# Performance work log

Hardware: AMD Instinct MI355X
Metric: run time of the kernel (lower is better)

## Reference

```python
"""Hybrid decoder trunk: DEPTH post-norm (DeepNorm) layers, each = macaron half-step SwiGLU FFN ->
parallel gated hybrid token mixer (stick-breaking attention | chunked causal spatial-gating MLP |
causal multi-scale pooling | Conformer convolution module) -> macaron half-step SwiGLU FFN.

Input  x: (BATCH, SEQ, D_MODEL) float32. Output: (BATCH, SEQ, D_MODEL).
All per-layer parameters are stacked along a leading DEPTH axis (nothing is shared across layers).
"""
import jax, jax.numpy as jnp
from jax import lax

D_MODEL = 1024
BATCH = 8
SEQ = 4096
DEPTH = 2

N_BRANCH = 4
BRANCH_W = D_MODEL // 4
HEAD_DIM = 64
SB_HEADS = BRANCH_W // HEAD_DIM
SB_BLOCK = 128
SG_CHUNK = 128
SG_GROUPS = 4
SG_GD = BRANCH_W // SG_GROUPS
POOL_WINDOWS = (2, 4, 8, 16)
POOL_GD = BRANCH_W // len(POOL_WINDOWS)
CONV_W = 31
D_FF = 2816
LN_EPS = 1e-5
DN_ALPHA = (2.0 * DEPTH) ** 0.25
DN_BETA = (8.0 * DEPTH) ** -0.25

A_Q0, A_K0, A_V0 = 0, BRANCH_W, 2 * BRANCH_W
B0 = 3 * BRANCH_W
C0 = B0 + 2 * BRANCH_W
D0 = C0 + BRANCH_W
IN_COLS = D0 + 2 * BRANCH_W


def layer_norm(x, g, b):
    xf = x.astype(jnp.float32)
    mu = jnp.mean(xf, axis=-1, keepdims=True)
    var = jnp.mean(jnp.square(xf - mu), axis=-1, keepdims=True)
    y = (xf - mu) * lax.rsqrt(var + LN_EPS) * g.astype(jnp.float32) + b.astype(jnp.float32)
    return y.astype(x.dtype)


def swiglu_ffn(x, w_in, w_out):
    a, u = jnp.split(x @ w_in, 2, axis=-1)
    return (jax.nn.silu(a) * u) @ w_out


def stick_breaking_attention(q, k, v):
    """q,k,v: (B,S,H,Dh). A[t,s] = sigmoid(z_ts) * prod_{s<j<t} (1 - sigmoid(z_tj)), s < t."""
    S = q.shape[1]
    scale = HEAD_DIM ** -0.5
    outs = []
    for i in range(S // SB_BLOCK):
        q0 = i * SB_BLOCK
        kend = q0 + SB_BLOCK
        qb = q[:, q0:kend]
        kb = k[:, :kend]
        vb = v[:, :kend]
        z = jnp.einsum('bqhd,bkhd->bhqk', qb, kb).astype(jnp.float32) * scale
        t_pos = q0 + jnp.arange(SB_BLOCK)[:, None]
        s_pos = jnp.arange(kend)[None, :]
        causal = s_pos < t_pos
        log_keep = jnp.where(causal, jax.nn.log_sigmoid(-z), 0.0)
        after = lax.cumsum(log_keep, axis=3, reverse=True) - log_keep
        w = jnp.where(causal, jnp.exp(jax.nn.log_sigmoid(z) + after), 0.0)
        outs.append(jnp.einsum('bhqk,bkhd->bqhd', w.astype(vb.dtype), vb))
    return jnp.concatenate(outs, axis=1)


def chunked_spatial_gating(uv, ln_g, ln_b, w_s, b_s):
    """uv: (B,S,2*BRANCH_W) after GELU. out = u * (W_s v + b) inside 128-chunks, causal per chunk."""
    B, S, _ = uv.shape
    u, v = jnp.split(uv, 2, axis=-1)
    v = layer_norm(v, ln_g, ln_b)
    vc = v.reshape(B, S // SG_CHUNK, SG_CHUNK, SG_GROUPS, SG_GD)
    mask = jnp.tril(jnp.ones((SG_CHUNK, SG_CHUNK), dtype=bool))
    ws = jnp.where(mask, w_s, jnp.zeros_like(w_s))
    mixed = jnp.einsum('gts,bcsgd->bctgd', ws, vc) + jnp.transpose(b_s)[None, None, :, :, None]
    return u * mixed.reshape(B, S, BRANCH_W)


def multiscale_pool(p, w_grp, scale):
    """p: (B,S,BRANCH_W). Group g: trailing mean over POOL_WINDOWS[g] positions minus the token."""
    B, S, _ = p.shape
    pf = p.astype(jnp.float32).reshape(B, S, len(POOL_WINDOWS), POOL_GD)
    cs = jnp.cumsum(pf, axis=1)
    pos = jnp.arange(S, dtype=jnp.float32)
    outs = []
    for gi, win in enumerate(POOL_WINDOWS):
        c = cs[:, :, gi]
        prev = jnp.pad(c, ((0, 0), (win, 0), (0, 0)))[:, :S]
        cnt = jnp.minimum(pos + 1.0, float(win))[None, :, None]
        outs.append((c - prev) / cnt - pf[:, :, gi])
    pooled = jnp.stack(outs, axis=2).astype(p.dtype)
    y = jnp.einsum('bsgc,gcd->bsgd', pooled, w_grp).reshape(B, S, BRANCH_W)
    return y * scale


def conformer_conv(h, w_dw, b_dw, ln_g, ln_b):
    """h: (B,S,2*BRANCH_W) pointwise projection output -> GLU -> causal depthwise conv -> LN -> swish."""
    a, g = jnp.split(h, 2, axis=-1)
    y = a * jax.nn.sigmoid(g)
    y = lax.conv_general_dilated(
        y, w_dw[:, None, :], window_strides=(1,), padding=[(CONV_W - 1, 0)],
        dimension_numbers=('NWC', 'WIO', 'NWC'), feature_group_count=BRANCH_W) + b_dw
    y = layer_norm(y, ln_g, ln_b)
    return jax.nn.silu(y)


def hybrid_mixer(x, w_in, gate_w, gate_b, branch_w, out_w, sg_ln_g, sg_ln_b, sg_w, sg_b,
                 pool_w, pool_scale, conv_w, conv_b, conv_ln_g, conv_ln_b):
    B, S, _ = x.shape
    h = x @ w_in
    q = h[..., A_Q0:A_K0].reshape(B, S, SB_HEADS, HEAD_DIM)
    k = h[..., A_K0:A_V0].reshape(B, S, SB_HEADS, HEAD_DIM)
    v = h[..., A_V0:B0].reshape(B, S, SB_HEADS, HEAD_DIM)
    y_a = stick_breaking_attention(q, k, v).reshape(B, S, BRANCH_W)
    y_b = chunked_spatial_gating(jax.nn.gelu(h[..., B0:C0]), sg_ln_g, sg_ln_b, sg_w, sg_b)
    y_c = multiscale_pool(h[..., C0:D0], pool_w, pool_scale)
    y_d = conformer_conv(h[..., D0:IN_COLS], conv_w, conv_b, conv_ln_g, conv_ln_b)
    merged = jnp.zeros_like(x)
    for n, y in enumerate((y_a, y_b, y_c, y_d)):
        gate = jax.nn.sigmoid(x @ gate_w[n] + gate_b[n])
        merged = merged + gate * (y @ branch_w[n])
    return merged @ out_w


def setup_inputs(seed: int = 0) -> dict:
    key = jax.random.key(seed)
    ks = jax.random.split(key, 24)
    f32 = jnp.float32
    L, D, BW = DEPTH, D_MODEL, BRANCH_W
    nrm = lambda k, shape, s: jax.random.normal(k, shape, f32) * s
    return {
        "x": jax.random.normal(ks[0], (BATCH, SEQ, D), f32),
        "ln_g": 1.0 + nrm(ks[1], (L, 3, D), 0.02),
        "ln_b": nrm(ks[2], (L, 3, D), 0.02),
        "ffn_w_in": nrm(ks[3], (L, 2, D, 2 * D_FF), D ** -0.5),
        "ffn_w_out": nrm(ks[4], (L, 2, D_FF, D), DN_BETA * D_FF ** -0.5),
        "mix_w_in": nrm(ks[5], (L, D, IN_COLS), D ** -0.5),
        "gate_w": nrm(ks[6], (L, N_BRANCH, D, D), D ** -0.5),
        "gate_b": nrm(ks[7], (L, N_BRANCH, D), 0.02),
        "branch_w": nrm(ks[8], (L, N_BRANCH, BW, D), BW ** -0.5),
        "out_w": nrm(ks[9], (L, D, D), DN_BETA * D ** -0.5),
        "sg_ln_g": 1.0 + nrm(ks[10], (L, BW), 0.02),
        "sg_ln_b": nrm(ks[11], (L, BW), 0.02),
        "sg_w": nrm(ks[12], (L, SG_GROUPS, SG_CHUNK, SG_CHUNK), SG_CHUNK ** -0.5),
        "sg_b": 1.0 + nrm(ks[13], (L, SG_GROUPS, SG_CHUNK), 0.02),
        "pool_w": nrm(ks[14], (L, len(POOL_WINDOWS), POOL_GD, POOL_GD), POOL_GD ** -0.5),
        "pool_scale": 1.0 + nrm(ks[15], (L, BW), 0.02),
        "conv_w": nrm(ks[16], (L, CONV_W, BW), CONV_W ** -0.5),
        "conv_b": nrm(ks[17], (L, BW), 0.02),
        "conv_ln_g": 1.0 + nrm(ks[18], (L, BW), 0.02),
        "conv_ln_b": nrm(ks[19], (L, BW), 0.02),
    }


def reference(x, ln_g, ln_b, ffn_w_in, ffn_w_out, mix_w_in, gate_w, gate_b, branch_w, out_w,
              sg_ln_g, sg_ln_b, sg_w, sg_b, pool_w, pool_scale, conv_w, conv_b, conv_ln_g, conv_ln_b):
    for l in range(DEPTH):
        x = layer_norm(DN_ALPHA * x + 0.5 * swiglu_ffn(x, ffn_w_in[l, 0], ffn_w_out[l, 0]),
                       ln_g[l, 0], ln_b[l, 0])
        m = hybrid_mixer(x, mix_w_in[l], gate_w[l], gate_b[l], branch_w[l], out_w[l],
                         sg_ln_g[l], sg_ln_b[l], sg_w[l], sg_b[l], pool_w[l], pool_scale[l],
                         conv_w[l], conv_b[l], conv_ln_g[l], conv_ln_b[l])
        x = layer_norm(DN_ALPHA * x + m, ln_g[l, 1], ln_b[l, 1])
        x = layer_norm(DN_ALPHA * x + 0.5 * swiglu_ffn(x, ffn_w_in[l, 1], ffn_w_out[l, 1]),
                       ln_g[l, 2], ln_b[l, 2])
    return x
```

## Files before the change

### kernel.hip

```cpp
#include <hip/hip_runtime.h>
#include <hip/hip_cooperative_groups.h>
#include <cstdio>
#include <cstdint>
namespace cg = cooperative_groups;

#define PROBE_TM 0
#define PROBE_N 2
#ifndef MK_MULTI_LAUNCH
#define MK_MULTI_LAUNCH 0
#endif

constexpr int BATCH = 8, SEQ = 4096, DM = 1024, MTOK = BATCH * SEQ, FF = 2816, BW = 256, INC = 2048, DEPTH = 2;
constexpr float LN_EPS = 1e-5f;
constexpr float DN_ALPHA = 1.41421356237f;
constexpr float LOG2E = 1.4426950408889634f;

#define LAS __attribute__((address_space(3)))
typedef unsigned short bf16_t;
typedef short bf16x8 __attribute__((ext_vector_type(8)));
typedef float f32x4 __attribute__((ext_vector_type(4)));
typedef float f32x16 __attribute__((ext_vector_type(16)));
typedef unsigned u32x4 __attribute__((ext_vector_type(4)));
typedef unsigned u32x2 __attribute__((ext_vector_type(2)));
typedef float f32x2 __attribute__((ext_vector_type(2)));
// ... 112 lines not shown
            const int row0 = u.pm * BM + wr * 64 + fr, col0 = u.pn * BM + wc * 32 + 8 * fq;
#pragma unroll
            for (int ai = 0; ai < 2; ++ai)
#pragma unroll
                for (int m = 0; m < 4; ++m) { bf16_t* rowp = O + (size_t)(row0 + ai * HALF + m * 16) * 4096 + col0;
#pragma unroll
                    for (int bj = 0; bj < 2; ++bj) { const f32x4 v0 = acc[ai][bj][m][0], v1 = acc[ai][bj][m][1]; u32x4 w; w.x = cvt_pk_bf16(v0[0], v0[1]); w.y = cvt_pk_bf16(v0[2], v0[3]); w.z = cvt_pk_bf16(v1[0], v1[1]); w.w = cvt_pk_bf16(v1[2], v1[3]);
                        *(u32x4*)(rowp + bj * HALF) = w; } }
        } else if (kind == 3) {
            bf16_t* SB = (bf16_t*)p0;
            const int row0 = u.pm * BM + wr * 64 + fr, cl0 = wc * 32 + 8 * fq;
            if (u.pn >= 6) {
                bf16_t* CGB = SB + (size_t)6 * MTOK * BW;
#pragma unroll
                for (int ai = 0; ai < 2; ++ai)
#pragma unroll
                    for (int m = 0; m < 4; ++m) {
                        bf16_t* rowp = CGB + (size_t)(row0 + ai * HALF + m * 16) * BW + (u.pn - 6) * 128 + cl0;
                        const f32x4 a0 = acc[ai][0][m][0], a1 = acc[ai][0][m][1], g0 = acc[ai][1][m][0], g1 = acc[ai][1][m][1];
                        const f32x4 y0 = a0 * sigmoid4(g0), y1 = a1 * sigmoid4(g1);
                        u32x4 w; w.x = cvt_pk_bf16(y0[0], y0[1]); w.y = cvt_pk_bf16(y0[2], y0[3]); w.z = cvt_pk_bf16(y1[0], y1[1]); w.w = cvt_pk_bf16(y1[2], y1[3]);
                        *(u32x4*)rowp = w;
                    }
            } else if (u.pn == 2 || u.pn == 4) {
                bf16_t* VT = SB + (size_t)u.pn * MTOK * BW;
                const bool act = (u.pn == 4);
#pragma unroll
                for (int ai = 0; ai < 2; ++ai)
#pragma unroll
                    for (int m = 0; m < 4; ++m) {
                        const int row = row0 + ai * HALF + m * 16, b = row >> 12, s = row & (SEQ - 1);
#pragma unroll
                        for (int bj = 0; bj < 2; ++bj) {
                            const int cl = bj * HALF + cl0;
                            f32x4 v0 = acc[ai][bj][m][0], v1 = acc[ai][bj][m][1];
                            if (act) {
                                v0 = gelu_tanh4(v0); v1 = gelu_tanh4(v1);
                                bf16_t* p = VT + ((size_t)(b * 4 + (cl >> 6)) * 64 + (cl & 63)) * SEQ + s;
                                p[0 * SEQ] = f2bf(v0[0]); p[1 * SEQ] = f2bf(v0[1]); p[2 * SEQ] = f2bf(v0[2]); p[3 * SEQ] = f2bf(v0[3]);
                                p[4 * SEQ] = f2bf(v1[0]); p[5 * SEQ] = f2bf(v1[1]); p[6 * SEQ] = f2bf(v1[2]); p[7 * SEQ] = f2bf(v1[3]);
                            } else {
                                const int ks = s & 31, rr = ks & 15, hh = (rr & 7) >> 2, ee = (rr & 3) + ((rr >> 3) << 2), d = cl & 63;
                                bf16_t* p = VT + (((((size_t)(b * 4 + (cl >> 6)) * (SEQ / 32) + (s >> 5)) * 2 + (ks >> 4)) * 2 + (d >> 5)) * 64 + (d & 31) + 32 * hh) * 8 + ee;
                                p[0 * 8] = f2bf(v0[0]); p[1 * 8] = f2bf(v0[1]); p[2 * 8] = f2bf(v0[2]); p[3 * 8] = f2bf(v0[3]);
                                p[4 * 8] = f2bf(v1[0]); p[5 * 8] = f2bf(v1[1]); p[6 * 8] = f2bf(v1[2]); p[7 * 8] = f2bf(v1[3]);
                            }
                        }
                    }
            } else if (u.pn == 1) {
                bf16_t* KF = SB + (size_t)MTOK * BW;
#pragma unroll
                for (int ai = 0; ai < 2; ++ai)
#pragma unroll
                    for (int m = 0; m < 4; ++m) {
                        const int row = row0 + ai * HALF + m * 16, b = row >> 12, s = row & (SEQ - 1);
#pragma unroll
                        for (int bj = 0; bj < 2; ++bj) {
                            const int cl = bj * HALF + cl0, d = cl & 63;
                            const f32x4 v0 = acc[ai][bj][m][0], v1 = acc[ai][bj][m][1];
                            u32x4 w; w.x = cvt_pk_bf16(v0[0], v0[1]); w.y = cvt_pk_bf16(v0[2], v0[3]); w.z = cvt_pk_bf16(v1[0], v1[1]); w.w = cvt_pk_bf16(v1[2], v1[3]);
                            *(u32x4*)(KF + ((((size_t)(b * 4 + (cl >> 6)) * (SEQ / 32) + (s >> 5)) * 4 + (d >> 4)) * 64 + (s & 31) + 32 * ((d >> 3) & 1)) * 8) = w;
                        }
                    }
            } else {
                bf16_t* O = SB + (size_t)u.pn * MTOK * BW;
                const float sc = u.pn == 0 ? 0.125f * LOG2E : 1.f;
                const bool act = (u.pn == 3);
#pragma unroll
                for (int ai = 0; ai < 2; ++ai)
#pragma unroll
                    for (int m = 0; m < 4; ++m) { bf16_t* rowp = O + (size_t)(row0 + ai * HALF + m * 16) * BW + cl0;
#pragma unroll
                        for (int bj = 0; bj < 2; ++bj) { f32x4 v0 = acc[ai][bj][m][0] * sc, v1 = acc[ai][bj][m][1] * sc;
                            if (act) {
                                v0 = gelu_tanh4(v0); v1 = gelu_tanh4(v1); }
                            u32x4 w; w.x = cvt_pk_bf16(v0[0], v0[1]); w.y = cvt_pk_bf16(v0[2], v0[3]); w.z = cvt_pk_bf16(v1[0], v1[1]); w.w = cvt_pk_bf16(v1[2], v1[3]);
                            *(u32x4*)(rowp + bj * HALF) = w; } }
            }
        } else {
            const bf16_t* P = (const bf16_t*)p0; const float* gate_b = (const float*)p1; bf16_t* MG = (bf16_t*)p2;
            const int mc = u.pn * 64 + wc * 16 + 4 * fq;
            f32x4 gb[4];
#pragma unroll
            for (int n = 0; n < 4; ++n) gb[n] = *(const f32x4*)(gate_b + n * DM + mc) * (-LOG2E);
#pragma unroll
            for (int ai = 0; ai < 2; ++ai) {
                u32x2 pw[1][4][4];
#pragma unroll
                for (int m = 0; m < 4; ++m) { const size_t row = (size_t)(u.pm * BM + ai * HALF + wr * 64 + m * 16 + fr);
#pragma unroll
                    for (int gn = 0; gn < 4; ++gn) pw[0][m][gn] = *(const u32x2*)(P + row * 4096 + gn * DM + mc); }
                asm volatile("" ::: "memory");
#pragma unroll
                for (int m = 0; m < 4; ++m) {
                    const size_t row = (size_t)(u.pm * BM + ai * HALF + wr * 64 + m * 16 + fr);
                    f32x4 sum = {0.f, 0.f, 0.f, 0.f};
#pragma unroll
                    for (int bj = 0; bj < 2; ++bj)
#pragma unroll
                        for (int n = 0; n < 2; ++n) {
                            const int gn = 2 * bj + n;
                            const u32x2 w2 = pw[0][m][gn];
                            const f32x4 pv = {bf_lo(w2.x), bf_hi(w2.x), bf_lo(w2.y), bf_hi(w2.y)};
                            const f32x4 t = acc[ai][bj][m][n] * (-LOG2E) + gb[gn];
                            f32x4 e; e[0] = __builtin_amdgcn_exp2f(t[0]); e[1] = __builtin_amdgcn_exp2f(t[1]); e[2] = __builtin_amdgcn_exp2f(t[2]); e[3] = __builtin_amdgcn_exp2f(t[3]);
                            const f32x4 d = e + 1.0f;
                            f32x4 r; r[0] = __builtin_amdgcn_rcpf(d[0]); r[1] = __builtin_amdgcn_rcpf(d[1]); r[2] = __builtin_amdgcn_rcpf(d[2]); r[3] = __builtin_amdgcn_rcpf(d[3]);
                            sum += r * pv;
                        }
                    u32x2 w; w.x = cvt_pk_bf16(sum[0], sum[1]); w.y = cvt_pk_bf16(sum[2], sum[3]);
                    *(u32x2*)(MG + row * DM + mc) = w;
                }
                asm volatile("" ::: "memory");
            }
        }
    }
};

__device__ __forceinline__ void glds_s(const char* gbase, unsigned voff, unsigned lds_dst) {
    unsigned keep;
    asm volatile("s_mov_b32 %0, m0\n\ts_mov_b32 m0, %3\n\ts_nop 2\n\tglobal_load_lds_dwordx4 %1, %2\n\ts_mov_b32 m0, %0" : "=&s"(keep) : "v"(voff), "s"(gbase), "s"(lds_dst) : "memory");
}
template <class Epi, class Sched>
__device__ __forceinline__ void gemm_phase(LAS unsigned char* lds, const Gemm g, const Sched& S, const Epi& E, const int tid) {
    const int wid = __builtin_amdgcn_readfirstlane(tid >> 6), lane = tid & 63, wr = wid >> 2, wc = wid & 3, fr = lane & 15, fq = lane >> 4;
    const int K = g.K, nt = K / BK;
    unsigned voffA, voffB;
    { int R, C; stage_rc(tid * 16, R, C); const int Rb = E.perm() ? ((R & ~31) + perm32(R & 31)) : R; voffA = (unsigned)(R * K + C) * 2u; voffB = (unsigned)(Rb * K + C) * 2u; }
    const size_t rstep = (size_t)64 * K * 2;
    const size_t kstep = (size_t)(BK * 2);
    const size_t hstep = (size_t)HALF * K * 2, tstep = 2 * hstep;
    const unsigned ldsb = (unsigned)(uintptr_t)lds + (unsigned)wid * 1024u;
    const int aoff = lds_byte(wr * 64 + fr, fq * 8), boff = lds_byte(wc * 32 + fr, fq * 8);
#define PG8_SA(b, h) (((b) * 2 + (h)) * HTB)
#define PG8_SB(b, h) ((4 + (b) * 2 + (h)) * HTB)
#define PG8_STAGE(bufoff, gbase, voff) do { glds_s((const char*)(gbase), (voff), ldsb + (bufoff)); glds_s((const char*)(gbase) + rstep, (voff), ldsb + (bufoff) + 8192u); } while (0)
#define PG8_LDA(dst, b, h) do { _Pragma("unroll") for (int m = 0; m < 4; ++m) _Pragma("unroll") for (int k = 0; k < 2; ++k) dst[m][k] = *(const LAS bf16x8*)(lds + PG8_SA(b, h) + aoff + m * 2048 + k * 1024); } while (0)
#define PG8_LDB(dst, b, h) do { _Pragma("unroll") for (int n = 0; n < 2; ++n) _Pragma("unroll") for (int k = 0; k < 2; ++k) dst[n][k] = *(const LAS bf16x8*)(lds + PG8_SB(b, h) + boff + n * 2048 + k * 1024); } while (0)
#define PG8_MMA(ai, bj, At, Bt) do { __builtin_amdgcn_s_setprio(1); _Pragma("unroll") for (int m = 0; m < 4; ++m) _Pragma("unroll") for (int n = 0; n < 2; ++n) _Pragma("unroll") for (int k = 0; k < 2; ++k) \
        acc[ai][bj][m][n] = __builtin_amdgcn_mfma_f32_16x16x32_bf16(Bt[n][k], At[m][k], acc[ai][bj][m][n], 0, 0, 0); __builtin_amdgcn_s_setprio(0); } while (0)
#define PG8_WAIT_V(n) asm volatile("s_waitcnt vmcnt(" #n ")" ::: "memory")
#define PG8_WAIT_L(n) asm volatile("s_waitcnt lgkmcnt(" #n ")" ::: "memory")
#define PG8_BAR __builtin_amdgcn_s_barrier()
#define PG8_SCHED __builtin_amdgcn_sched_barrier(0)
    Unit cur, nxt; int ui = 0;
    if (!S.next(0, cur)) return;
    Acc acc;
#pragma unroll
    for (int a = 0; a < 2; ++a)
#pragma unroll
        for (int b = 0; b < 2; ++b)
#pragma unroll
            for (int m = 0; m < 4; ++m)
#pragma unroll
                for (int n = 0; n < 2; ++n) acc[a][b][m][n] = (f32x4){0.f, 0.f, 0.f, 0.f};
    bf16x8 At[4][2], B0[2][2], B1[2][2];
    const char* cA = (const char*)g.A + (size_t)cur.pm * tstep + cur.ao; const char* cB = (const char*)g.Bt + (size_t)cur.pn * tstep;
    PG8_STAGE(PG8_SB(0, 0), cB, voffB); PG8_STAGE(PG8_SB(0, 1), cB + hstep, voffB); PG8_STAGE(PG8_SA(0, 0), cA, voffA); PG8_STAGE(PG8_SA(0, 1), cA + hstep, voffA);
    if (wr == 1) PG8_BAR;
    PG8_WAIT_V(2); PG8_BAR;
    PG8_STAGE(PG8_SB(1, 0), cB + kstep, voffB); PG8_STAGE(PG8_SA(1, 0), cA + kstep, voffA); PG8_STAGE(PG8_SB(1, 1), cB + hstep + kstep, voffB);
    PG8_WAIT_V(6); PG8_BAR;
    for (;;) {
        const bool has_next = S.next(ui + 1, nxt);
        const char* nA = has_next ? (const char*)g.A + (size_t)nxt.pm * tstep + nxt.ao : cA; const char* nB = has_next ? (const char*)g.Bt + (size_t)nxt.pn * tstep : cB;
        for (int t = 0; t < nt; t += 2) {
            const bool last = (t == nt - 2);
            const char* a1 = cA + (size_t)(t + 1) * kstep;
            const char* a2 = last ? nA : cA + (size_t)(t + 2) * kstep; const char* b2 = last ? nB : cB + (size_t)(t + 2) * kstep;
            const char* a3 = a2 + kstep; const char* b3 = b2 + kstep;
            const bool relax = (t == 0) && (ui > 0);
            PG8_LDB(B0, 0, 0); PG8_LDB(B1, 0, 1); PG8_SCHED; PG8_LDA(At, 0, 0); if (!relax) PG8_STAGE(PG8_SA(1, 1), a1 + hstep, voffA);
            if (relax) PG8_WAIT_V(16); else PG8_WAIT_V(8);
            PG8_WAIT_L(0); PG8_BAR; PG8_MMA(0, 0, At, B0); PG8_MMA(0, 1, At, B1); PG8_BAR; PG8_SCHED;
            PG8_LDA(At, 0, 1); PG8_STAGE(PG8_SB(0, 0), b2, voffB); PG8_STAGE(PG8_SB(0, 1), b2 + hstep, voffB); PG8_STAGE(PG8_SA(0, 0), a2, voffA);
            if (relax) PG8_WAIT_V(16); else PG8_WAIT_V(8);
            PG8_WAIT_L(0); PG8_BAR; PG8_MMA(1, 0, At, B0); PG8_MMA(1, 1, At, B1); PG8_BAR; PG8_SCHED;
            PG8_LDB(B0, 1, 0); PG8_LDB(B1, 1, 1); PG8_SCHED; PG8_LDA(At, 1, 0); PG8_STAGE(PG8_SA(0, 1), a2 + hstep, voffA);
            if (relax) PG8_WAIT_V(16); else PG8_WAIT_V(8);
            PG8_WAIT_L(0); PG8_BAR; PG8_MMA(0, 0, At, B0); PG8_MMA(0, 1, At, B1); PG8_BAR; PG8_SCHED;
            PG8_LDA(At, 1, 1); PG8_STAGE(PG8_SB(1, 0), b3, voffB); PG8_STAGE(PG8_SB(1, 1), b3 + hstep, voffB); PG8_STAGE(PG8_SA(1, 0), a3, voffA);
            PG8_WAIT_V(8); PG8_WAIT_L(0); PG8_BAR; PG8_MMA(1, 0, At, B0); PG8_MMA(1, 1, At, B1); PG8_BAR; PG8_SCHED;
        }
        if (wr == 0) PG8_BAR;
        if (has_next) PG8_STAGE(PG8_SA(1, 1), nA + kstep + hstep, voffA);
        E(acc, cur, wr, wc, fr, fq);
        if (!has_next) break;
#pragma unroll
        for (int a = 0; a < 2; ++a)
#pragma unroll
            for (int b = 0; b < 2; ++b)
#pragma unroll
                for (int m = 0; m < 4; ++m)
#pragma unroll
                    for (int n = 0; n < 2; ++n) acc[a][b][m][n] = (f32x4){0.f, 0.f, 0.f, 0.f};
        cur = nxt; cA = nA; cB = nB; ++ui;
        if (wr == 1) PG8_BAR;
    }
    PG8_WAIT_V(0);
    PG8_BAR;
#undef PG8_SA
#undef PG8_SB
#undef PG8_STAGE
#undef PG8_LDA
#undef PG8_LDB
#undef PG8_MMA
#undef PG8_WAIT_V
#undef PG8_WAIT_L
#undef PG8_BAR
#undef PG8_SCHED
}
}

constexpr size_t MiB = 1u << 20;
constexpr size_t WS_W = 1 * MiB;
constexpr size_t WL_UP0 = 0, WL_UP1 = 11534336, WL_DN0 = 23068672, WL_DN1 = 28835840, WL_IN = 34603008, WL_GATE = 38797312, WL_BR = 47185920, WL_OUT = 49283072, WL_SIZE = 51380224;
constexpr size_t WS_XB = 100 * MiB;
constexpr size_t WS_H = 164 * MiB;
constexpr size_t WS_YC = 164 * MiB;
constexpr size_t WS_QB = 228 * MiB, WS_KB = 244 * MiB, WS_VT = 260 * MiB, WS_UB = 276 * MiB, WS_V2B = 292 * MiB, WS_PLB = 308 * MiB, WS_CGB = 324 * MiB;
constexpr size_t WS_P = 256 * MiB;
constexpr size_t WS_YLAST = 384 * MiB;
constexpr size_t WS_END = 512 * MiB;
static_assert(WS_W + 2 * WL_SIZE <= WS_XB && WS_H + (size_t)MTOK * FF * 2 <= 340 * MiB && WS_CGB + 16 * MiB <= 340 * MiB, "ws map");

constexpr int RING_BYTES = 131072, LDS_BYTES = 147456, MISC_OFF = RING_BYTES + 320;
constexpr size_t WS_STATS = 128 * 1024;
constexpr size_t WS_LNP = 768 * 1024;
constexpr size_t WS_POOLWT = 400 * 1024;
constexpr size_t WS_SGW = 512 * 1024;
constexpr size_t WS_CTL = 0, CTL_ZERO_BYTES = 65536; constexpr int CW_BAR = 4096;

__device__ __forceinline__ int dst_row(int mode, int n, int aux) {
    if (mode == 0) return n + aux;
    if (mode == 1) { const int isup = n >= FF ? 1 : 0, j = isup ? n - FF : n; return 256 * (j >> 7) + 128 * isup + (j & 127); }
    if (mode == 2) { if (n < 1536) return n; const int c = (n - 1536) & 255, isg = (n - 1536) >> 8; return 256 * (6 + (c >> 7)) + 128 * isg + (c & 127); }
    { const int pn = n >> 6, wc = (n >> 4) & 3, rest = n & 15; return 256 * pn + 128 * (aux >> 1) + 32 * wc + 16 * (aux & 1) + rest; }
}
__device__ __forceinline__ void transpose_item(const float* W, int K, int N, bf16_t* WT, int mode, int aux, LAS float* scr, int item, int lane) {
    const int nblk = N / 32, kb = item / nblk, nb = item % nblk, k0 = 64 * kb, n0 = 32 * nb;
#pragma unroll 8
    for (int i = 0; i < 32; ++i) { const int kk = 2 * i + (lane >> 5); scr[kk * 33 + (lane & 31)] = W[(size_t)(k0 + kk) * N + n0 + (lane & 31)]; }
    asm volatile("s_waitcnt lgkmcnt(0)" ::: "memory");
    const int c = lane & 7;
#pragma unroll
    for (int j = 0; j < 4; ++j) { const int n = (lane >> 3) + 8 * j; const LAS float* s = scr + (8 * c) * 33 + n;
        u32x4 o; o.x = cvt_pk_bf16(s[0 * 33], s[1 * 33]); o.y = cvt_pk_bf16(s[2 * 33], s[3 * 33]); o.z = cvt_pk_bf16(s[4 * 33], s[5 * 33]); o.w = cvt_pk_bf16(s[6 * 33], s[7 * 33]);
        *(u32x4*)(WT + (size_t)dst_row(mode, n0 + n, aux) * K + k0 + 8 * c) = o; }
    asm volatile("s_waitcnt lgkmcnt(0)" ::: "memory");
}

__device__ __forceinline__ void ln_pass(const float* YF, float* OUT, const bf16_t* YB, bf16_t* XB, float* stats, const float* g, const float* b, bool final, int gw, int NGW, int lane) {
    if (final) {
        f32x4 gg[4], bb[4];
#pragma unroll
        for (int j = 0; j < 4; ++j) { gg[j] = ((const f32x4*)g)[lane + 64 * j]; bb[j] = ((const f32x4*)b)[lane + 64 * j]; }
        for (int m = gw; m < MTOK; m += NGW) {
            const f32x4* xr = (const f32x4*)(YF + (size_t)m * DM) + lane; f32x4* orow = (f32x4*)(OUT + (size_t)m * DM) + lane;
            f32x4 v[4]; float s = 0.f;
#pragma unroll
            for (int j = 0; j < 4; ++j) { v[j] = xr[64 * j]; s += (v[j].x + v[j].y) + (v[j].z + v[j].w); }
            const float mean = wave_sum(s) * (1.f / DM); float s2 = 0.f;
#pragma unroll
            for (int j = 0; j < 4; ++j) { v[j] = v[j] - mean; s2 += (v[j].x * v[j].x + v[j].y * v[j].y) + (v[j].z * v[j].z + v[j].w * v[j].w); }
            const float rstd = 1.f / sqrtf(wave_sum(s2) * (1.f / DM) + ln_eps_s());
#pragma unroll
            for (int j = 0; j < 4; ++j) orow[64 * j] = v[j] * rstd * gg[j] + bb[j];
        }
    } else {
        f32x4 gg[4], bb[4];
#pragma unroll
        for (int j = 0; j < 2; ++j) { gg[2 * j] = ((const f32x4*)g)[128 * j + 2 * lane]; gg[2 * j + 1] = ((const f32x4*)g)[128 * j + 2 * lane + 1]; bb[2 * j] = ((const f32x4*)b)[128 * j + 2 * lane]; bb[2 * j + 1] = ((const f32x4*)b)[128 * j + 2 * lane + 1]; }
        for (int m = gw; m < MTOK; m += NGW) {
            const u32x4* xr = (const u32x4*)(YB + (size_t)m * DM) + lane; u32x4* orow = (u32x4*)(XB + (size_t)m * DM) + lane;
            const u32x4 r0 = xr[0], r1 = xr[64];
            f32x4 v[4] = {{bf_lo(r0.x), bf_hi(r0.x), bf_lo(r0.y), bf_hi(r0.y)}, {bf_lo(r0.z), bf_hi(r0.z), bf_lo(r0.w), bf_hi(r0.w)},
                          {bf_lo(r1.x), bf_hi(r1.x), bf_lo(r1.y), bf_hi(r1.y)}, {bf_lo(r1.z), bf_hi(r1.z), bf_lo(r1.w), bf_hi(r1.w)}};
            float s = 0.f;
#pragma unroll
            for (int j = 0; j < 4; ++j) s += (v[j].x + v[j].y) + (v[j].z + v[j].w);
            const float mean = wave_sum(s) * (1.f / DM); float s2 = 0.f;
#pragma unroll
            for (int j = 0; j < 4; ++j) { v[j] = v[j] - mean; s2 += (v[j].x * v[j].x + v[j].y * v[j].y) + (v[j].z * v[j].z + v[j].w * v[j].w); }
            const float rstd = 1.f / sqrtf(wave_sum(s2) * (1.f / DM) + ln_eps_s());
            f32x4 o[4];
#pragma unroll
            for (int j = 0; j < 4; ++j) o[j] = v[j] * rstd * gg[j] + bb[j];
            u32x4 w0, w1;
            w0.x = cvt_pk_bf16(o[0].x, o[0].y); w0.y = cvt_pk_bf16(o[0].z, o[0].w); w0.z = cvt_pk_bf16(o[1].x, o[1].y); w0.w = cvt_pk_bf16(o[1].z, o[1].w);
            w1.x = cvt_pk_bf16(o[2].x, o[2].y); w1.y = cvt_pk_bf16(o[2].z, o[2].w); w1.z = cvt_pk_bf16(o[3].x, o[3].y); w1.w = cvt_pk_bf16(o[3].z, o[3].w);
            orow[0] = w0; orow[64] = w1;
            if (lane == 0) *(f32x2*)(stats + (size_t)m * 2) = (f32x2){mean, rstd};
        }
    }
}


__device__ __forceinline__ void ld_u16_s12(unsigned (&r)[12], unsigned voff, const void* const (&p)[12]) {
    asm volatile(
        "s_nop 4\n\t"
        "global_load_ushort %0, %12, %13\n\t"
        "global_load_ushort %1, %12, %14\n\t"
        "global_load_ushort %2, %12, %15\n\t"
        "global_load_ushort %3, %12, %16\n\t"
        "global_load_ushort %4, %12, %17\n\t"
        "global_load_ushort %5, %12, %18\n\t"
        "global_load_ushort %6, %12, %19\n\t"
        "global_load_ushort %7, %12, %20\n\t"
        "global_load_ushort %8, %12, %21\n\t"
        "global_load_ushort %9, %12, %22\n\t"
        "global_load_ushort %10, %12, %23\n\t"
        "global_load_ushort %11, %12, %24\n\t"
        "s_waitcnt vmcnt(0)"
        : "=&v"(r[0]), "=&v"(r[1]), "=&v"(r[2]), "=&v"(r[3]), "=&v"(r[4]), "=&v"(r[5]), "=&v"(r[6]), "=&v"(r[7]), "=&v"(r[8]), "=&v"(r[9]), "=&v"(r[10]), "=&v"(r[11])
        : "v"(voff), "s"(p[0]), "s"(p[1]), "s"(p[2]), "s"(p[3]), "s"(p[4]), "s"(p[5]), "s"(p[6]), "s"(p[7]), "s"(p[8]), "s"(p[9]), "s"(p[10]), "s"(p[11])
        : "memory");
}
__device__ __forceinline__ void ld_u16_s8(unsigned (&r)[8], unsigned voff, const void* const (&p)[8]) {
    asm volatile(
        "s_nop 4\n\t"
        "global_load_ushort %0, %8, %9\n\t"
        "global_load_ushort %1, %8, %10\n\t"
        "global_load_ushort %2, %8, %11\n\t"
        "global_load_ushort %3, %8, %12\n\t"
        "global_load_ushort %4, %8, %13\n\t"
        "global_load_ushort %5, %8, %14\n\t"
        "global_load_ushort %6, %8, %15\n\t"
        "global_load_ushort %7, %8, %16\n\t"
        "s_waitcnt vmcnt(0)"
        : "=&v"(r[0]), "=&v"(r[1]), "=&v"(r[2]), "=&v"(r[3]), "=&v"(r[4]), "=&v"(r[5]), "=&v"(r[6]), "=&v"(r[7])
        : "v"(voff), "s"(p[0]), "s"(p[1]), "s"(p[2]), "s"(p[3]), "s"(p[4]), "s"(p[5]), "s"(p[6]), "s"(p[7])
        : "memory");
}
__device__ __forceinline__ void ld_u16_s4(unsigned (&r)[4], unsigned voff, const void* const (&p)[4]) {
// ... 279 lines not shown
        }
    }
    __syncthreads();
}

#define XB_TMO      128
#define XB_XCNT(j)  (256  + 64 * (j))
#define XB_XSUB(j)  (1280 + 64 * (j))
#define XB_XGEN(j)  (2304 + 64 * (j))
#define XB_TOP      3328
#define XB_TOPGEN   3392
#define XCD_BAR_WORDS 3456
#define XB_SPIN_CAP (1u << 18)
__device__ __forceinline__ unsigned xb_ld(unsigned* p)              { return __hip_atomic_load(p, __ATOMIC_RELAXED, __HIP_MEMORY_SCOPE_AGENT); }
__device__ __forceinline__ unsigned xb_add(unsigned* p, unsigned v) { return __hip_atomic_fetch_add(p, v, __ATOMIC_RELAXED, __HIP_MEMORY_SCOPE_AGENT); }
__device__ __forceinline__ unsigned xb_xcc_id() { return (unsigned)__builtin_amdgcn_s_getreg((3 << 11) | 20) & 0xFu; }
#define XB_SPIN(cond, bar) do { unsigned _sp = 0; while (cond) { __builtin_amdgcn_s_sleep(1); \
    if ((++_sp & 255u) == 0u) { if (xb_ld(&(bar)[XB_TMO])) break; if (_sp > XB_SPIN_CAP) { atomicAdd(&(bar)[XB_TMO], 1u); break; } } } } while (0)
__device__ __forceinline__ void xcd_barrier_complete(unsigned* bar, unsigned x, unsigned& nloc, unsigned& nx) {
    const unsigned G = gridDim.x * gridDim.y * gridDim.z;
    unsigned sum, cnt, mine, sp = 0u;
    for (;;) {
        sum = 0u; cnt = 0u; mine = 0u;
#pragma unroll
        for (unsigned j = 0; j < 16; ++j) { const unsigned c = xb_ld(&bar[XB_XCNT(j)]); sum += c; cnt += (c > 0u) ? 1u : 0u; mine = (j == x) ? c : mine; }
        if (sum == G) break;
        __builtin_amdgcn_s_sleep(1);
        if ((++sp & 255u) == 0u) { if (xb_ld(&bar[XB_TMO])) break; if (sp > XB_SPIN_CAP) { atomicAdd(&bar[XB_TMO], 1u); break; } }
    }
    nloc = mine > 0u ? mine : 1u; nx = cnt > 0u ? cnt : 1u;
}
__device__ __forceinline__ void xcd_barrier(unsigned* bar, volatile LAS unsigned* st) {
    asm volatile("s_waitcnt vmcnt(0)" ::: "memory");
    __syncthreads();
    if (threadIdx.x == 0) {
        const unsigned x = xb_xcc_id();
        __builtin_amdgcn_s_waitcnt(0);
        unsigned nloc = st[0], nx = st[1];
        if (nloc == 0u) { xcd_barrier_complete(bar, x, nloc, nx); st[0] = nloc; st[1] = nx; }
        const unsigned old = xb_add(&bar[XB_XSUB(x)], 1u);
        const unsigned gen = old / nloc;
        if (old + 1u == (gen + 1u) * nloc) {
            __builtin_amdgcn_fence(__ATOMIC_RELEASE, "agent");
            asm volatile("s_waitcnt vmcnt(0)" ::: "memory");
            const unsigned og = xb_add(&bar[XB_TOP], 1u);
            const unsigned tg = og / nx;
            if (og + 1u == (tg + 1u) * nx) xb_add(&bar[XB_TOPGEN], 1u);
            else XB_SPIN(xb_ld(&bar[XB_TOPGEN]) == tg, bar);
            __builtin_amdgcn_fence(__ATOMIC_ACQUIRE, "agent");
            xb_add(&bar[XB_XGEN(x)], 1u);
            asm volatile("s_waitcnt vmcnt(0)" ::: "memory");
        } else {
            XB_SPIN(xb_ld(&bar[XB_XGEN(x)]) == gen, bar);
            __builtin_amdgcn_fence(__ATOMIC_ACQUIRE, "agent");
            asm volatile("s_waitcnt vmcnt(0)" ::: "memory");
        }
    }
    __syncthreads();
}

struct Args { const float* in[20]; float* out; unsigned char* ws; int ph_lo, ph_hi; };
constexpr int N_PHASES = 1 + DEPTH * 12;

__global__ void __launch_bounds__(512, 2) __attribute__((amdgpu_waves_per_eu(2, 2))) mk_fwd(Args a_) {
    extern __shared__ __attribute__((aligned(16))) unsigned char lds_raw[];
    cg::grid_group grid = cg::this_grid();
    LAS unsigned char* lds = (LAS unsigned char*)lds_raw;
    const int hi = a_.ph_hi;
    if (threadIdx.x < 64) ((LAS unsigned*)(lds + RING_BYTES))[threadIdx.x * 4 + 0] = 0u, ((LAS unsigned*)(lds + RING_BYTES))[threadIdx.x * 4 + 1] = 0u, ((LAS unsigned*)(lds + RING_BYTES))[threadIdx.x * 4 + 2] = 0u, ((LAS unsigned*)(lds + RING_BYTES))[threadIdx.x * 4 + 3] = 0u;
    __syncthreads();
    if (threadIdx.x == 0) (void)xb_add((unsigned*)(a_.ws + WS_CTL) + CW_BAR + XB_XCNT(xb_xcc_id()), 1u);
    int dup_done = 0; (void)dup_done;
    if (a_.ph_lo == 0) {
        const Args __attribute__((address_space(4)))* ap = (const Args __attribute__((address_space(4)))*)__builtin_amdgcn_kernarg_segment_ptr(); asm volatile("" : "+s"(ap));
        const Args __attribute__((address_space(4)))& a = *ap;
        int bx = blockIdx.x, G = gridDim.x; asm volatile("" : "+s"(bx), "+s"(G));
        int tid = threadIdx.x; asm volatile("" : "+v"(tid));
        const int lane = tid & 63, wave = __builtin_amdgcn_readfirstlane(tid >> 6);
        const int vcu = (G % 8 == 0) ? (bx % 8) * (G / 8) + bx / 8 : bx;
        const int gw = vcu * 8 + wave, NGW = G * 8;
        unsigned char* ws = a.ws;
        {
            LAS float* scr = (LAS float*)(lds + wave * 16384);
            constexpr int NL = 12544;
            for (int it = gw; it < DEPTH * NL; it += NGW) {
                const int l = it / NL; int r = it % NL;
                bf16_t* wl = (bf16_t*)(ws + WS_W + (size_t)l * WL_SIZE);
                if (r < 5632) { const int f = r / 2816; transpose_item(a.in[3] + (size_t)(l * 2 + f) * DM * 2 * FF, DM, 2 * FF, wl + (f ? WL_UP1 : WL_UP0) / 2, 1, 0, scr, r % 2816, lane); continue; } r -= 5632;
                if (r < 2816) { const int f = r / 1408; transpose_item(a.in[4] + (size_t)(l * 2 + f) * FF * DM, FF, DM, wl + (f ? WL_DN1 : WL_DN0) / 2, 0, 0, scr, r % 1408, lane); continue; } r -= 2816;
                if (r < 1024) { transpose_item(a.in[5] + (size_t)l * DM * INC, DM, INC, wl + WL_IN / 2, 2, 0, scr, r, lane); continue; } r -= 1024;
                if (r < 2048) { const int n = r / 512; transpose_item(a.in[6] + (size_t)(l * 4 + n) * DM * DM, DM, DM, wl + WL_GATE / 2, 3, n, scr, r % 512, lane); continue; } r -= 2048;
                if (r < 512) { const int n = r / 128; transpose_item(a.in[8] + (size_t)(l * 4 + n) * BW * DM, BW, DM, wl + WL_BR / 2, 0, n * DM, scr, r % 128, lane); continue; } r -= 512;
                transpose_item(a.in[9] + (size_t)l * DM * DM, DM, DM, wl + WL_OUT / 2, 0, 0, scr, r, lane);
            }
            for (int i = gw * 64 + lane; i < DEPTH * 4 * 128 * 128; i += NGW * 64) { const int t = (i >> 7) & 127, s = i & 127; ((bf16_t*)(ws + WS_SGW))[i] = f2bf(s <= t ? a.in[12][i] : 0.f); }
            for (int i = gw * 64 + lane; i < DEPTH * 3 * DM; i += NGW * 64) { const int k = i / DM, c = i % DM; ((float*)(ws + WS_LNP))[(k * 2) * DM + c] = a.in[1][i]; ((float*)(ws + WS_LNP))[(k * 2 + 1) * DM + c] = a.in[2][i]; }
            for (int i = gw * 64 + lane; i < DEPTH * 4 * 64 * 64; i += NGW * 64) { const int lg = i >> 12, c = (i >> 6) & 63, d = i & 63; ((bf16_t*)(ws + WS_POOLWT))[(size_t)(lg * 64 + d) * 72 + c] = f2bf(a.in[14][i]); }
            const float* x_in = a.in[0]; bf16_t* XB = (bf16_t*)(ws + WS_XB);
            for (size_t i = (size_t)gw * 64 + lane; i < (size_t)MTOK * DM / 8; i += (size_t)NGW * 64) {
                const f32x4 v0 = ((const f32x4*)x_in)[2 * i], v1 = ((const f32x4*)x_in)[2 * i + 1];
                u32x4 w; w.x = cvt_pk_bf16(v0.x, v0.y); w.y = cvt_pk_bf16(v0.z, v0.w); w.z = cvt_pk_bf16(v1.x, v1.y); w.w = cvt_pk_bf16(v1.z, v1.w);
                ((u32x4*)XB)[i] = w;
            }
        }
        if (hi > 1) xcd_barrier((unsigned*)(ws + WS_CTL) + CW_BAR, (volatile LAS unsigned*)(lds + MISC_OFF));
        if (hi < 0) grid.sync();
    }
    for (int ph = (a_.ph_lo > 0 ? a_.ph_lo : 1); ph < hi; ++ph) {
        const Args __attribute__((address_space(4)))* ap = (const Args __attribute__((address_space(4)))*)__builtin_amdgcn_kernarg_segment_ptr(); asm volatile("" : "+s"(ap));
        const Args __attribute__((address_space(4)))& a = *ap;
        int bx = blockIdx.x, G = gridDim.x; asm volatile("" : "+s"(bx), "+s"(G));
        int tid = threadIdx.x; asm volatile("" : "+v"(tid));
        const int lane = tid & 63, wave = __builtin_amdgcn_readfirstlane(tid >> 6);
        const int vcu = (G % 8 == 0) ? (bx % 8) * (G / 8) + bx / 8 : bx;
        const int gw = vcu * 8 + wave, NGW = G * 8;
        unsigned char* ws = a.ws;
        {
            const int l = (ph - 1) / 12, s = (ph - 1) % 12;
            const unsigned char* wl = ws + WS_W + (size_t)l * WL_SIZE;
            if (s == 2 || s == 8 || s == 11) {
                const int k = s == 2 ? 0 : s == 8 ? 1 : 2;
                ln_pass((const float*)(ws + WS_YLAST), a.out, (const bf16_t*)a.out, (bf16_t*)(ws + WS_XB), (float*)(ws + WS_STATS), a.in[1] + (size_t)(l * 3 + k) * DM, a.in[2] + (size_t)(l * 3 + k) * DM, l == DEPTH - 1 && k == 2, gw, NGW, lane);
            } else if (s == 4) {
                bf16_t* YC = (bf16_t*)(ws + WS_YC);
                const bf16_t *QB = (const bf16_t*)(ws + WS_QB), *KB = (const bf16_t*)(ws + WS_KB), *VT = (const bf16_t*)(ws + WS_VT), *UB = (const bf16_t*)(ws + WS_UB), *V2B = (const bf16_t*)(ws + WS_V2B), *PLB = (const bf16_t*)(ws + WS_PLB), *CGB = (const bf16_t*)(ws + WS_CGB);
#ifndef SKIP_SG
                for (int rr = 0; rr < (PROBE_TM == 1 ? 3 : 1); ++rr)
                for (int it = vcu; it < MTOK / 128; it += G) sg_item(l, it, lds, UB, V2B, YC + (size_t)MTOK * BW, (const bf16_t*)(ws + WS_SGW) + (size_t)l * 4 * 128 * 128, a.in[10], a.in[11], a.in[13], lane, wave);
#endif
                {
                    const u32x4* srcw = (const u32x4*)(ws + WS_POOLWT + (size_t)l * 4 * 64 * 72 * 2);
                    for (int i = tid; i < 4 * 64 * 72 * 2 / 16; i += 512) ((LAS u32x4*)(lds + 65536))[i] = srcw[i];
                    __syncthreads();
                }
#ifndef SKIP_POOL
                for (int rr = 0; rr < (PROBE_TM == 2 ? 3 : 1); ++rr)
                for (int it = vcu; it < MTOK / 64; it += G) pool_item(l, it, lds, PLB, YC, a.in[14], a.in[15], tid, lane, wave);
#endif
#ifndef SKIP_CONV
                for (int rr = 0; rr < (PROBE_TM == 3 ? 3 : 1); ++rr)
                for (int it = vcu; it < MTOK / 64; it += G) conv_item(l, it, lds, CGB, YC, a.in[16], a.in[17], a.in[18], a.in[19], tid, lane, wave);
#endif
#ifndef SKIP_ATTN
                for (int rr = 0; rr < (PROBE_TM == 4 ? 3 : 1); ++rr)
                for (int it = gw; it < BATCH * 4 * (SEQ / 32); it += NGW) attn_item(it, QB, KB, VT, YC, lane);
#endif
            } else {
                pg8::Gemm g; pg8::EpiAny E; pg8::StaticOrder S;
                E.p1 = nullptr; E.p2 = nullptr; E.p3 = ws + WS_STATS; E.p4 = nullptr; E.f0 = 0.f; E.f1 = 0.f;
                if (s == 0 || s == 9) {
                    g = pg8::Gemm{(const bf16_t*)(ws + WS_XB), (const bf16_t*)(wl + (s ? WL_UP1 : WL_UP0)), DM}; S.init(2 * FF, G, bx, 0);
                    E.kind = 0; E.p0 = ws + WS_H;
                } else if (s == 1 || s == 10) {
                    g = pg8::Gemm{(const bf16_t*)(ws + WS_H), (const bf16_t*)(wl + (s == 10 ? WL_DN1 : WL_DN0)), FF}; S.init(DM, G, bx, 0);
                    E.kind = 1; E.p0 = (ph == 2) ? (void*)(ws + WS_XB) : (void*)a.out; E.p1 = a.out; E.f0 = DN_ALPHA; E.f1 = 0.5f;
                    if (ph != 2) E.p2 = ws + WS_LNP + (size_t)((l * 3 + (s == 1 ? 0 : 2)) - 1) * 2 * DM * 4;
                    if (l == DEPTH - 1 && s == 10) E.p4 = ws + WS_YLAST;
                } else if (s == 3) {
                    g = pg8::Gemm{(const bf16_t*)(ws + WS_XB), (const bf16_t*)(wl + WL_IN), DM}; S.init(INC, G, bx, 0);
                    E.kind = 3; E.p0 = ws + WS_QB;
                } else if (s == 5) {
                    g = pg8::Gemm{(const bf16_t*)(ws + WS_YC), (const bf16_t*)(wl + WL_BR), BW}; S.init(4 * DM, G, bx, 1);
                    E.kind = 2; E.p0 = ws + WS_P;
                } else if (s == 6) {
                    g = pg8::Gemm{(const bf16_t*)(ws + WS_XB), (const bf16_t*)(wl + WL_GATE), DM}; S.init(4 * DM, G, bx, 0);
                    E.kind = 4; E.p0 = ws + WS_P; E.p1 = (void*)(a.in[7] + (size_t)l * 4 * DM); E.p2 = ws + WS_YC;
                } else {
                    g = pg8::Gemm{(const bf16_t*)(ws + WS_YC), (const bf16_t*)(wl + WL_OUT), DM}; S.init(DM, G, bx, 0);
                    E.kind = 1; E.p0 = a.out; E.p1 = a.out; E.f0 = DN_ALPHA; E.f1 = 1.0f; E.p2 = ws + WS_LNP + (size_t)(l * 3) * 2 * DM * 4;
                }
#ifndef SKIP_GEMM
                pg8::gemm_phase(lds, g, S, E, tid);
#endif
            }
        }
        if (ph + 1 < hi) {
            xcd_barrier((unsigned*)(ws + WS_CTL) + CW_BAR, (volatile LAS unsigned*)(lds + MISC_OFF));
        }
#ifdef PROBE_DUP
        if (ph > 0 && (ph - 1) % 12 == PROBE_DUP && dup_done < PROBE_N - 1) { ++dup_done; --ph; } else dup_done = 0;
#endif
    }
}

extern "C" void kernel_launch(void* const* d_in, const int* in_sizes, int n_in, void* d_out, int out_size, void* d_ws, size_t ws_size, hipStream_t stream) {
    static int grid = 0;
    if (grid == 0) {
        if (n_in != 20 || in_sizes[0] != MTOK * DM || out_size != MTOK * DM || ws_size < WS_END) { fprintf(stderr, "kernel_launch: unexpected shapes / workspace (n_in %d, ws %zu); nothing launched\n", n_in, ws_size); grid = -1; return; }
        int dev = 0, cus = 0, per_cu = 0;
        if (hipGetDevice(&dev) != hipSuccess || hipDeviceGetAttribute(&cus, hipDeviceAttributeMultiprocessorCount, dev) != hipSuccess) { grid = -1; return; }
        if (hipFuncSetAttribute((const void*)mk_fwd, hipFuncAttributeMaxDynamicSharedMemorySize, LDS_BYTES) != hipSuccess) { fprintf(stderr, "kernel_launch: hipFuncSetAttribute failed\n"); grid = -1; return; }
        if (hipOccupancyMaxActiveBlocksPerMultiprocessor(&per_cu, (const void*)mk_fwd, 512, LDS_BYTES) != hipSuccess || per_cu < 1) { fprintf(stderr, "kernel_launch: occupancy query says %d\n", per_cu); per_cu = 1; }
        (void)hipGetLastError();
        grid = cus;
    }
    if (grid < 0) return;
    if (hipMemsetAsync((char*)d_ws + WS_CTL, 0, CTL_ZERO_BYTES, stream) != hipSuccess) { fprintf(stderr, "kernel_launch: hipMemsetAsync failed\n"); return; }
    Args a{};
    for (int i = 0; i < 20; ++i) a.in[i] = (const float*)d_in[i];
    a.out = (float*)d_out; a.ws = (unsigned char*)d_ws;
#if MK_MULTI_LAUNCH
    for (int p = 0; p < N_PHASES; ++p) {
        a.ph_lo = p; a.ph_hi = p + 1;
        void* args[] = {&a};
        hipError_t e = hipLaunchCooperativeKernel((const void*)mk_fwd, dim3(grid), dim3(512), args, LDS_BYTES, stream);
        if (e != hipSuccess) { fprintf(stderr, "kernel_launch: launch %d failed: %s\n", p, hipGetErrorString(e)); break; }
    }
#else
    a.ph_lo = 0; a.ph_hi = N_PHASES;
    void* args[] = {&a};
    hipError_t e = hipLaunchCooperativeKernel((const void*)mk_fwd, dim3(grid), dim3(512), args, LDS_BYTES, stream);
    if (e != hipSuccess) fprintf(stderr, "kernel_launch: cooperative launch failed: %s (grid %d)\n", hipGetErrorString(e), grid);
#endif
}
```

Baseline: 3.750 ms.

## Defer next-layer weight conversion into the mixer phase and use sigmoid4 in gate epilogue

The startup phase now transposes and converts only layer 0's weights to bf16. Layer 1's weights are converted at the end of layer 0's mixer phase (pool/conv/attention), which is meant to spread the conversion across a phase that may not saturate memory and to shorten the serial prologue. The gate epilogue also swaps the hand-written exp2/rcp sigmoid for a sigmoid4 helper and no longer pre-scales the gate bias. This risks lengthening the mixer phase and depends on sigmoid4 being both defined and equivalent.

```diff
diff --git a/kernel.hip b/kernel.hip
--- a/kernel.hip
+++ b/kernel.hip
@@ -218,7 +218,7 @@
             const int mc = u.pn * 64 + wc * 16 + 4 * fq;
             f32x4 gb[4];
 #pragma unroll
-            for (int n = 0; n < 4; ++n) gb[n] = *(const f32x4*)(gate_b + n * DM + mc) * (-LOG2E);
+            for (int n = 0; n < 4; ++n) gb[n] = *(const f32x4*)(gate_b + n * DM + mc);
 #pragma unroll
             for (int ai = 0; ai < 2; ++ai) {
                 u32x2 pw[1][4][4];
@@ -238,11 +238,7 @@
                             const int gn = 2 * bj + n;
                             const u32x2 w2 = pw[0][m][gn];
                             const f32x4 pv = {bf_lo(w2.x), bf_hi(w2.x), bf_lo(w2.y), bf_hi(w2.y)};
-                            const f32x4 t = acc[ai][bj][m][n] * (-LOG2E) + gb[gn];
-                            f32x4 e; e[0] = __builtin_amdgcn_exp2f(t[0]); e[1] = __builtin_amdgcn_exp2f(t[1]); e[2] = __builtin_amdgcn_exp2f(t[2]); e[3] = __builtin_amdgcn_exp2f(t[3]);
-                            const f32x4 d = e + 1.0f;
-                            f32x4 r; r[0] = __builtin_amdgcn_rcpf(d[0]); r[1] = __builtin_amdgcn_rcpf(d[1]); r[2] = __builtin_amdgcn_rcpf(d[2]); r[3] = __builtin_amdgcn_rcpf(d[3]);
-                            sum += r * pv;
+                            sum += sigmoid4(acc[ai][bj][m][n] + gb[gn]) * pv;
                         }
                     u32x2 w; w.x = cvt_pk_bf16(sum[0], sum[1]); w.y = cvt_pk_bf16(sum[2], sum[3]);
                     *(u32x2*)(MG + row * DM + mc) = w;
@@ -386,6 +382,21 @@
     asm volatile("s_waitcnt lgkmcnt(0)" ::: "memory");
 }
 
+__device__ __forceinline__ void convert_layer_weights(int l, const float* w_up, const float* w_dn, const float* w_in, const float* w_gate, const float* w_br, const float* w_out,
+                                                      unsigned char* ws, LAS float* scr, int gw, int NGW, int lane) {
+    constexpr int NL = 12544;
+    bf16_t* wl = (bf16_t*)(ws + WS_W + (size_t)l * WL_SIZE);
+    for (int it = gw; it < NL; it += NGW) {
+        int r = it;
+        if (r < 5632) { const int f = r / 2816; transpose_item(w_up + (size_t)(l * 2 + f) * DM * 2 * FF, DM, 2 * FF, wl + (f ? WL_UP1 : WL_UP0) / 2, 1, 0, scr, r % 2816, lane); continue; } r -= 5632;
+        if (r < 2816) { const int f = r / 1408; transpose_item(w_dn + (size_t)(l * 2 + f) * FF * DM, FF, DM, wl + (f ? WL_DN1 : WL_DN0) / 2, 0, 0, scr, r % 1408, lane); continue; } r -= 2816;
+        if (r < 1024) { transpose_item(w_in + (size_t)l * DM * INC, DM, INC, wl + WL_IN / 2, 2, 0, scr, r, lane); continue; } r -= 1024;
+        if (r < 2048) { const int n = r / 512; transpose_item(w_gate + (size_t)(l * 4 + n) * DM * DM, DM, DM, wl + WL_GATE / 2, 3, n, scr, r % 512, lane); continue; } r -= 2048;
+        if (r < 512) { const int n = r / 128; transpose_item(w_br + (size_t)(l * 4 + n) * BW * DM, BW, DM, wl + WL_BR / 2, 0, n * DM, scr, r % 128, lane); continue; } r -= 512;
+        transpose_item(w_out + (size_t)l * DM * DM, DM, DM, wl + WL_OUT / 2, 0, 0, scr, r, lane);
+    }
+}
+
 __device__ __forceinline__ void ln_pass(const float* YF, float* OUT, const bf16_t* YB, bf16_t* XB, float* stats, const float* g, const float* b, bool final, int gw, int NGW, int lane) {
     if (final) {
         f32x4 gg[4], bb[4];
@@ -831,17 +842,7 @@
         unsigned char* ws = a.ws;
         {
             LAS float* scr = (LAS float*)(lds + wave * 16384);
-            constexpr int NL = 12544;
-            for (int it = gw; it < DEPTH * NL; it += NGW) {
-                const int l = it / NL; int r = it % NL;
-                bf16_t* wl = (bf16_t*)(ws + WS_W + (size_t)l * WL_SIZE);
-                if (r < 5632) { const int f = r / 2816; transpose_item(a.in[3] + (size_t)(l * 2 + f) * DM * 2 * FF, DM, 2 * FF, wl + (f ? WL_UP1 : WL_UP0) / 2, 1, 0, scr, r % 2816, lane); continue; } r -= 5632;
-                if (r < 2816) { const int f = r / 1408; transpose_item(a.in[4] + (size_t)(l * 2 + f) * FF * DM, FF, DM, wl + (f ? WL_DN1 : WL_DN0) / 2, 0, 0, scr, r % 1408, lane); continue; } r -= 2816;
-                if (r < 1024) { transpose_item(a.in[5] + (size_t)l * DM * INC, DM, INC, wl + WL_IN / 2, 2, 0, scr, r, lane); continue; } r -= 1024;
-                if (r < 2048) { const int n = r / 512; transpose_item(a.in[6] + (size_t)(l * 4 + n) * DM * DM, DM, DM, wl + WL_GATE / 2, 3, n, scr, r % 512, lane); continue; } r -= 2048;
-                if (r < 512) { const int n = r / 128; transpose_item(a.in[8] + (size_t)(l * 4 + n) * BW * DM, BW, DM, wl + WL_BR / 2, 0, n * DM, scr, r % 128, lane); continue; } r -= 512;
-                transpose_item(a.in[9] + (size_t)l * DM * DM, DM, DM, wl + WL_OUT / 2, 0, 0, scr, r, lane);
-            }
+            convert_layer_weights(0, a.in[3], a.in[4], a.in[5], a.in[6], a.in[8], a.in[9], ws, scr, gw, NGW, lane);
             for (int i = gw * 64 + lane; i < DEPTH * 4 * 128 * 128; i += NGW * 64) { const int t = (i >> 7) & 127, s = i & 127; ((bf16_t*)(ws + WS_SGW))[i] = f2bf(s <= t ? a.in[12][i] : 0.f); }
             for (int i = gw * 64 + lane; i < DEPTH * 3 * DM; i += NGW * 64) { const int k = i / DM, c = i % DM; ((float*)(ws + WS_LNP))[(k * 2) * DM + c] = a.in[1][i]; ((float*)(ws + WS_LNP))[(k * 2 + 1) * DM + c] = a.in[2][i]; }
             for (int i = gw * 64 + lane; i < DEPTH * 4 * 64 * 64; i += NGW * 64) { const int lg = i >> 12, c = (i >> 6) & 63, d = i & 63; ((bf16_t*)(ws + WS_POOLWT))[(size_t)(lg * 64 + d) * 72 + c] = f2bf(a.in[14][i]); }
@@ -894,6 +895,10 @@
                 for (int rr = 0; rr < (PROBE_TM == 4 ? 3 : 1); ++rr)
                 for (int it = gw; it < BATCH * 4 * (SEQ / 32); it += NGW) attn_item(it, QB, KB, VT, YC, lane);
 #endif
+                if (l + 1 < DEPTH) {
+                    __syncthreads();
+                    convert_layer_weights(l + 1, a.in[3], a.in[4], a.in[5], a.in[6], a.in[8], a.in[9], ws, (LAS float*)(lds + wave * 16384), gw, NGW, lane);
+                }
             } else {
                 pg8::Gemm g; pg8::EpiAny E; pg8::StaticOrder S;
                 E.p1 = nullptr; E.p2 = nullptr; E.p3 = ws + WS_STATS; E.p4 = nullptr; E.f0 = 0.f; E.f1 = 0.f;
```

Result: no change. 3.698 ms, median of 3 (-1.4%).
